# Kernel tuning notes

Measured on AMD Instinct MI355X. Metric: run time of the kernel, lower is better.

The kernel has to match this reference:

```python
"""Hybrid bidirectional encoder block (DEPTH layers, parallel head groups).

Per layer:
  mixing sub-layer: adaLN-modulated pre-RMSNorm -> ONE combined input projection whose
  columns are partitioned into [Fourier group | query heads | key heads | value heads].
  Fourier group: 8 channel groups of 64; real part of the 2-D DFT over (positions, group
  channels) followed by a per-group linear map (FNet style).
  Attention group: 8 query heads / 2 kv heads (GQA), QK RMS-norm, windowed (+-128 tokens)
  attention in banded 128-query blocks, T5 relative-position bias (table shared by all
  layers) and a learned per-head sink logit.
  Head-group outputs are concatenated -> ONE output projection -> adaLN gate -> residual.
  channel sub-layer: adaLN-modulated pre-RMSNorm -> expert-choice routed SwiGLU MoE
  (16 experts, each picks its top-C tokens of its own sequence, C = 2*SEQ/16) -> adaLN gate
  -> residual.

Inputs: x (BATCH, SEQ, D_MODEL), c (BATCH, D_MODEL), parameters stacked over DEPTH except
the shared relative-bias table (N_BUCKETS, N_Q_HEADS).
Output: (BATCH, SEQ, D_MODEL).
"""
import math
import jax, jax.numpy as jnp
from jax import lax

D_MODEL = 1024
BATCH = 32
SEQ = 2048
DEPTH = 1

HEAD_DIM = 64
MIX_WIDTH = D_MODEL
ATTN_WIDTH = MIX_WIDTH // 2
FOURIER_WIDTH = MIX_WIDTH - ATTN_WIDTH
N_FOURIER_GROUPS = FOURIER_WIDTH // HEAD_DIM
N_Q_HEADS = ATTN_WIDTH // HEAD_DIM
Q_PER_KV = 4
N_KV_HEADS = N_Q_HEADS // Q_PER_KV
KV_WIDTH = N_KV_HEADS * HEAD_DIM
IN_PROJ_WIDTH = FOURIER_WIDTH + ATTN_WIDTH + 2 * KV_WIDTH
WINDOW = 128
BLOCK = 128
N_BUCKETS = 32
MAX_DISTANCE = 128
N_EXPERTS = 16
CAPACITY_FACTOR = 2
D_EXPERT = 1024
N_ADA = 6
EPS = 1e-6


def rmsnorm(x, g):
    xf = x.astype(jnp.float32)
    y = xf * lax.rsqrt(jnp.mean(xf * xf, axis=-1, keepdims=True) + EPS)
    return (y * g.astype(jnp.float32)).astype(x.dtype)


def t5_bucket(rel):
    """Bidirectional T5 bucket of rel = key_pos - query_pos (int32)."""
    half = N_BUCKETS // 2
    max_exact = half // 2
    ret = jnp.where(rel > 0, half, 0)
    n = jnp.abs(rel)
    nf = jnp.maximum(n, 1).astype(jnp.float32)
    large = max_exact + (jnp.log(nf / max_exact) / math.log(MAX_DISTANCE / max_exact)
                         * (half - max_exact)).astype(jnp.int32)
    large = jnp.minimum(large, half - 1)
    return ret + jnp.where(n < max_exact, n, large)


def fourier_mix(u, w_f, b_f):
    B, S, _ = u.shape
    ug = u.reshape(B, S, N_FOURIER_GROUPS, HEAD_DIM).astype(jnp.float32)
    mixed = jnp.fft.fft2(ug, axes=(1, 3), norm="ortho").real.astype(u.dtype)
    y = jnp.einsum('bsgc,gcd->bsgd', mixed, w_f) + b_f
    return y.reshape(B, S, FOURIER_WIDTH)


def windowed_gqa(q, k, v, rel_bias, sink):
    B, S = q.shape[:2]
    nb = S // BLOCK
    span = BLOCK + 2 * WINDOW
    pad = ((0, 0), (WINDOW, WINDOW), (0, 0), (0, 0))
    kp = jnp.pad(k, pad)
    vp = jnp.pad(v, pad)
    rel = jnp.arange(span)[None, :] - WINDOW - jnp.arange(BLOCK)[:, None]
    bias = rel_bias[t5_bucket(rel)].astype(jnp.float32)
    bias = bias.transpose(2, 0, 1).reshape(N_KV_HEADS, Q_PER_KV, BLOCK, span)
    band = jnp.abs(rel) <= WINDOW
    sink_l = sink.astype(jnp.float32).reshape(N_KV_HEADS, Q_PER_KV, 1, 1)
    scale = HEAD_DIM ** -0.5

    def one_block(i):
        start = i * BLOCK
        qb = lax.dynamic_slice_in_dim(q, start, BLOCK, axis=1)
        kb = lax.dynamic_slice_in_dim(kp, start, span, axis=1)
        vb = lax.dynamic_slice_in_dim(vp, start, span, axis=1)
        kpos = start - WINDOW + jnp.arange(span)
        valid = band & ((kpos >= 0) & (kpos < S))[None, :]
        logits = jnp.einsum('bqkrd,bjkd->bkrqj', qb, kb).astype(jnp.float32) * scale + bias
        logits = jnp.where(valid, logits, -jnp.inf)
        m = jnp.maximum(jnp.max(logits, axis=-1, keepdims=True), sink_l)
        p = jnp.exp(logits - m)
        denom = jnp.sum(p, axis=-1, keepdims=True) + jnp.exp(sink_l - m)
        return jnp.einsum('bkrqj,bjkd->bqkrd', (p / denom).astype(vb.dtype), vb)

    outs = lax.map(one_block, jnp.arange(nb))
    return outs.transpose(1, 0, 2, 3, 4, 5).reshape(B, S, ATTN_WIDTH)


def expert_choice_moe(h, w_router, w_gate, w_up, w_down):
    B, S, D = h.shape
    cap = CAPACITY_FACTOR * S // N_EXPERTS
    aff = jax.nn.softmax(jnp.einsum('bsd,de->bse', h, w_router).astype(jnp.float32), axis=-1)
    g, idx = lax.top_k(aff.transpose(0, 2, 1), cap)
    xin = jax.vmap(lambda hb, ib: hb[ib])(h, idx)
    a = jnp.einsum('becd,edf->becf', xin, w_gate)
    u = jnp.einsum('becd,edf->becf', xin, w_up)
    y = jnp.einsum('becf,efd->becd', jax.nn.silu(a) * u, w_down)
    y = y * g[..., None].astype(y.dtype)
    return jax.vmap(lambda yb, ib: jnp.zeros((S, D), yb.dtype)
                    .at[ib.reshape(-1)].add(yb.reshape(-1, D)))(y, idx)


def setup_inputs(seed: int = 0) -> dict:
    key = jax.random.key(seed)
    ks = jax.random.split(key, 18)
    f32 = jnp.float32
    nrm = lambda k, shape, s: jax.random.normal(k, shape, f32) * s
    L, D = DEPTH, D_MODEL
    return {
        "x": nrm(ks[0], (BATCH, SEQ, D), 1.0),
        "c": nrm(ks[1], (BATCH, D), 1.0),
        "rel_bias": nrm(ks[2], (N_BUCKETS, N_Q_HEADS), 0.5),
        "w_ada": nrm(ks[3], (L, D, N_ADA * D), 0.5 * D ** -0.5),
        "b_ada": nrm(ks[4], (L, N_ADA * D), 0.02),
        "norm_mix_g": 1.0 + nrm(ks[5], (L, D), 0.02),
        "norm_ffn_g": 1.0 + nrm(ks[6], (L, D), 0.02),
        "w_in": nrm(ks[7], (L, D, IN_PROJ_WIDTH), D ** -0.5),
        "w_fourier": nrm(ks[8], (L, N_FOURIER_GROUPS, HEAD_DIM, HEAD_DIM), HEAD_DIM ** -0.5),
        "b_fourier": nrm(ks[9], (L, N_FOURIER_GROUPS, HEAD_DIM), 0.02),
        "q_norm_g": 1.0 + nrm(ks[10], (L, HEAD_DIM), 0.02),
        "k_norm_g": 1.0 + nrm(ks[11], (L, HEAD_DIM), 0.02),
        "sink": nrm(ks[12], (L, N_Q_HEADS), 1.0),
        "w_out": nrm(ks[13], (L, MIX_WIDTH, D), MIX_WIDTH ** -0.5),
        "w_router": nrm(ks[14], (L, D, N_EXPERTS), D ** -0.5),
        "w_gate": nrm(ks[15], (L, N_EXPERTS, D, D_EXPERT), D ** -0.5),
        "w_up": nrm(ks[16], (L, N_EXPERTS, D, D_EXPERT), D ** -0.5),
        "w_down": nrm(ks[17], (L, N_EXPERTS, D_EXPERT, D), D_EXPERT ** -0.5),
    }


def reference(x, c, rel_bias, w_ada, b_ada, norm_mix_g, norm_ffn_g, w_in, w_fourier,
              b_fourier, q_norm_g, k_norm_g, sink, w_out, w_router, w_gate, w_up, w_down):
    B, S, _ = x.shape
    split_cols = [FOURIER_WIDTH, FOURIER_WIDTH + ATTN_WIDTH, FOURIER_WIDTH + ATTN_WIDTH + KV_WIDTH]
    c_act = jax.nn.silu(c)
    for l in range(DEPTH):
        mod = jnp.einsum('bd,de->be', c_act, w_ada[l]) + b_ada[l]
        sh1, sc1, g1, sh2, sc2, g2 = [m[:, None, :] for m in jnp.split(mod, N_ADA, axis=-1)]

        h = rmsnorm(x, norm_mix_g[l]) * (1.0 + sc1) + sh1
        proj = jnp.einsum('bsd,de->bse', h, w_in[l])
        u_f, q, k, v = jnp.split(proj, split_cols, axis=-1)
        q = rmsnorm(q.reshape(B, S, N_KV_HEADS, Q_PER_KV, HEAD_DIM), q_norm_g[l])
        k = rmsnorm(k.reshape(B, S, N_KV_HEADS, HEAD_DIM), k_norm_g[l])
        v = v.reshape(B, S, N_KV_HEADS, HEAD_DIM)
        y_f = fourier_mix(u_f, w_fourier[l], b_fourier[l])
        y_a = windowed_gqa(q, k, v, rel_bias, sink[l])
        mixed = jnp.einsum('bse,ed->bsd', jnp.concatenate([y_f, y_a], axis=-1), w_out[l])
        x = x + g1 * mixed

        h2 = rmsnorm(x, norm_ffn_g[l]) * (1.0 + sc2) + sh2
        x = x + g2 * expert_choice_moe(h2, w_router[l], w_gate[l], w_up[l], w_down[l])
    return x
```

## Files before the change

kernel.hip:

```cpp
#include <hip/hip_runtime.h>
#include <cstdio>
#include <cstdint>

#define LAS __attribute__((address_space(3)))
#define GAS __attribute__((address_space(1)))
typedef unsigned short bf16;
typedef unsigned v4u __attribute__((ext_vector_type(4)));
typedef unsigned v2u __attribute__((ext_vector_type(2)));
typedef float f32x4 __attribute__((ext_vector_type(4)));
typedef short bf16x8 __attribute__((ext_vector_type(8)));

constexpr int NB = 32, SEQ = 2048, DM = 1024, MTOK = NB * SEQ;
constexpr int NPROJ = 1280, FW = 512, KOUT = 1024;
constexpr int NEXP = 16, CAP = 256, DEXP = 1024, NPAIR = NB * NEXP, NSLOT = NPAIR * CAP;
constexpr int NADA = 6 * DM;
constexpr float EPS = 1e-6f;
constexpr float LOG2E = 1.4426950408889634f;

constexpr size_t MiB = 1u << 20;
constexpr size_t WS_CTL = 0, CTL_BYTES = 1 * MiB;
constexpr size_t WS_MOD = 1 * MiB;
constexpr size_t WS_MAT = 1 * MiB + 896 * 1024;
constexpr size_t WS_MBT = 1 * MiB + 960 * 1024;
constexpr size_t WS_WIN = 2 * MiB;
// ... 70 lines not shown
    const float* w_ada = a->in[I_WADA]; const float* b_ada = a->in[I_BADA];
    const int wave = tid >> 6, lane = tid & 63, kk = lane >> 5, j = lane & 31;
    for (int it = blockIdx.x; it < 256; it += G) {
        const int col0 = it * 24;
        float acc[32];
#pragma unroll
        for (int b = 0; b < 32; ++b) acc[b] = 0.f;
        if (j < 24) {
#pragma unroll 1
            for (int hf = 0; hf < 4; ++hf) {
                float w[16];
#pragma unroll
                for (int i = 0; i < 16; ++i) w[i] = w_ada[(size_t)(wave * 128 + 2 * (hf * 16 + i) + kk) * NADA + col0 + j];
#pragma unroll
                for (int i = 0; i < 16; ++i) { const int k = wave * 128 + 2 * (hf * 16 + i) + kk;
#pragma unroll
                    for (int b4 = 0; b4 < 8; ++b4) { const f32x4 cv = *(const LAS f32x4*)(cs + k * 32 + 4 * b4); acc[4 * b4] += cv.x * w[i]; acc[4 * b4 + 1] += cv.y * w[i]; acc[4 * b4 + 2] += cv.z * w[i]; acc[4 * b4 + 3] += cv.w * w[i]; }
                    asm volatile("" ::: "memory"); }
            }
        }
        __syncthreads();
        LAS float* part = (LAS float*)lds;
        if (j < 24) {
#pragma unroll
            for (int b = 0; b < 32; ++b) part[((wave * 2 + kk) * 32 + b) * 24 + j] = acc[b]; }
        __syncthreads();
        for (int o = tid; o < 768; o += NTHR) { const int bb = o / 24, jj = o % 24; float s = b_ada[col0 + jj];
            for (int p = 0; p < 16; ++p) s += part[(p * 32 + bb) * 24 + jj];
            MOD[bb * NADA + col0 + jj] = s; }
        __syncthreads();
        if (it + G < 256) { p0_fill_cs(c, cs, tid); __syncthreads(); }
    }
}
__device__ __forceinline__ void p0_item_load(const float* src, int N, int lane, f32x4 (&v)[16]) {
#pragma unroll
    for (int i = 0; i < 16; ++i) v[i] = __builtin_nontemporal_load((const f32x4*)(src + (size_t)(4 * i + (lane >> 4)) * N + 4 * (lane & 15)));
}
__device__ __forceinline__ void p0_item_to_lds(const f32x4 (&v)[16], LAS float* scr, int lane) {
#pragma unroll
    for (int i = 0; i < 16; ++i) { const int kk = 4 * i + (lane >> 4); *(LAS f32x4*)(scr + kk * 64 + 4 * ((lane & 15) ^ (kk >> 3))) = v[i]; }
    asm volatile("s_waitcnt lgkmcnt(0)" ::: "memory");
}
__device__ __forceinline__ void p0_item_bf16(const f32x4 (&v)[16], bf16* WT, int ldk, int drow0, int hi_off, LAS float* scr, int k0, int lane) {
    p0_item_to_lds(v, scr, lane);
    const int c = lane & 7;
#pragma unroll
    for (int j = 0; j < 8; ++j) { const int n = (lane >> 3) + 8 * j; float e[8];
#pragma unroll
        for (int t = 0; t < 8; ++t) e[t] = scr[(8 * c + t) * 64 + 4 * ((n >> 2) ^ c) + (n & 3)];
        v4u o; o.x = pk2(e[0], e[1]); o.y = pk2(e[2], e[3]); o.z = pk2(e[4], e[5]); o.w = pk2(e[6], e[7]);
        *(v4u*)(WT + (size_t)(drow0 + (n & 31) + hi_off * (n >> 5)) * ldk + k0 + 8 * c) = o; }
    asm volatile("s_waitcnt lgkmcnt(0)" ::: "memory");
}
__device__ __forceinline__ void p0_item_fp8(const f32x4 (&v)[16], unsigned char* WT, int drow0, LAS float* scr, int k0, int lane) {
    p0_item_to_lds(v, scr, lane);
    const int n = lane;
#pragma unroll
    for (int c = 0; c < 8; c += 2) { float e[16];
#pragma unroll
        for (int t = 0; t < 16; ++t) { const int k = 8 * c + t; e[t] = scr[k * 64 + 4 * ((n >> 2) ^ (k >> 3)) + (n & 3)] * W8S; }
        v4u o; o.x = pk4_fp8(e[0], e[1], e[2], e[3]); o.y = pk4_fp8(e[4], e[5], e[6], e[7]); o.z = pk4_fp8(e[8], e[9], e[10], e[11]); o.w = pk4_fp8(e[12], e[13], e[14], e[15]);
        *(v4u*)(WT + (size_t)(drow0 + n) * 1024 + k0 + 8 * c) = o; }
    asm volatile("s_waitcnt lgkmcnt(0)" ::: "memory");
}
__device__ __forceinline__ void p0_maps(KArgs a, LAS unsigned char* lds, int tid, int G) {
    LAS float* wf = (LAS float*)lds;
    LAS float* ct = wf + 4096;
    LAS float* st = ct + 64;
    bf16* MAT = (bf16*)(a->ws + WS_MAT); bf16* MBT = (bf16*)(a->ws + WS_MBT);
    const float* w_f = a->in[I_WF];
    const float scale = 0.0027621358640099515f;
    for (int g = blockIdx.x; g < 8; g += G) {
        for (int i = tid; i < 4096; i += NTHR) wf[i] = w_f[g * 4096 + i];
        if (tid < 64) { ct[tid] = cospif((float)tid / 32.f); st[tid] = sinpif((float)tid / 32.f); }
        __syncthreads();
        for (int o = tid; o < 4096; o += NTHR) { const int d = o >> 6, c = o & 63; float sc = 0.f, ss = 0.f;
            for (int m = 0; m < 64; ++m) { const float w = wf[m * 64 + d]; const int ph = (m * c) & 63; sc += ct[ph] * w; ss += st[ph] * w; }
            MAT[g * 4096 + o] = (bf16)f2bf(sc * scale); MBT[g * 4096 + o] = (bf16)f2bf(-ss * scale); }
        __syncthreads();
    }
}
__device__ __forceinline__ void p0_rest(KArgs a, LAS unsigned char* lds, int tid, int wave, int lane, int vcu, int G) {
    LAS float* scr = (LAS float*)(lds + wave * 16384);
    const int gw = vcu * NWAVES + wave, NGW = G * NWAVES;
    bf16* WIN_T = (bf16*)(a->ws + WS_WIN); bf16* WOUT_T = (bf16*)(a->ws + WS_WOUT); unsigned char* WGU = a->ws + WS_WGU; unsigned char* WD = a->ws + WS_WD;
    constexpr int I_A = 16 * 20, I_B = 16 * 16, I_E = 16 * 16;
    constexpr int NITEMS = I_A + I_B + 16 * 3 * I_E;
    auto src_of = [&](int it, const float*& src, int& N) { int r = it;
        if (r < I_A) { const int kb = r / 20, nb = r % 20; N = NPROJ; src = a->in[I_WIN] + (size_t)(kb * 64) * NPROJ + nb * 64; return; }
        r -= I_A;
        if (r < I_B) { const int kb = r / 16, nb = r % 16; N = DM; src = a->in[I_WOUT] + (size_t)(kb * 64) * DM + nb * 64; return; }
        r -= I_B;
        const int e = r / (3 * I_E), r2 = r % (3 * I_E), which = r2 / I_E, r3 = r2 % I_E, kb = r3 / 16, nb = r3 % 16;
        if (which == 0) { N = DEXP; src = a->in[I_WG] + (size_t)e * DM * DEXP + (size_t)(kb * 64) * DEXP + nb * 64; }
        else if (which == 1) { N = DEXP; src = a->in[I_WU] + (size_t)e * DM * DEXP + (size_t)(kb * 64) * DEXP + nb * 64; }
        else { N = DM; src = a->in[I_WD] + (size_t)e * DEXP * DM + (size_t)(kb * 64) * DM + nb * 64; } };
    f32x4 cur[16], nxt[16];
    { const float* src; int N; if (gw < NITEMS) { src_of(gw, src, N); p0_item_load(src, N, lane, cur); } }
    for (int it = gw; it < NITEMS; it += NGW) {
        if (it + NGW < NITEMS) { const float* src; int N; src_of(it + NGW, src, N); p0_item_load(src, N, lane, nxt); }
        int r = it;
        if (r < I_A) { const int kb = r / 20, nb = r % 20, n0 = nb * 64;
            const int t = n0 >> 8, hh = (n0 & 255) >> 6, drow = 256 * t + 32 * hh;
            p0_item_bf16(cur, WIN_T, DM, drow, 128, scr, kb * 64, lane); }
        else if (r < I_A + I_B) { r -= I_A; const int kb = r / 16, nb = r % 16; p0_item_bf16(cur, WOUT_T, KOUT, nb * 64, 32, scr, kb * 64, lane); }
        else { r -= I_A + I_B;
            const int e = r / (3 * I_E), r2 = r % (3 * I_E), which = r2 / I_E, r3 = r2 % I_E, kb = r3 / 16, nb = r3 % 16, n0 = nb * 64;
            if (which == 2) p0_item_fp8(cur, WD + (size_t)e * 1024 * 1024, n0, scr, kb * 64, lane);
            else p0_item_fp8(cur, WGU + (size_t)e * 2048 * 1024, 256 * (n0 >> 7) + 128 * which + (n0 & 127), scr, kb * 64, lane); }
#pragma unroll
        for (int i = 0; i < 16; ++i) cur[i] = nxt[i];
    }
    bf16* T = (bf16*)(a->ws + WS_T);
    for (int r = gw; r < 2048; r += NGW) {
#pragma unroll
        for (int i2 = 0; i2 < 2; ++i2) { const int s0 = i2 * 512 + lane * 8; float v[8];
#pragma unroll
            for (int j = 0; j < 8; ++j) { const int sp = s0 + j;
                v[j] = (r < 1024) ? cospif((float)((r * sp) & 2047) / 1024.f) : sinpif((float)(((r - 1024) * sp) & 2047) / 1024.f); }
            v4u o; o.x = pk2(v[0], v[1]); o.y = pk2(v[2], v[3]); o.z = pk2(v[4], v[5]); o.w = pk2(v[6], v[7]);
            *(v4u*)(T + (size_t)r * 1024 + s0) = o; }
    }
}

__device__ __forceinline__ void ld_row_f32(const float* p, int lane, f32x4 (&v)[4]) {
    v[0] = __builtin_nontemporal_load((const f32x4*)(p + 8 * lane)); v[1] = __builtin_nontemporal_load((const f32x4*)(p + 8 * lane + 4)); v[2] = __builtin_nontemporal_load((const f32x4*)(p + 512 + 8 * lane)); v[3] = __builtin_nontemporal_load((const f32x4*)(p + 512 + 8 * lane + 4)); }
__device__ __forceinline__ void ld_row_f32c(const float* p, int lane, f32x4 (&v)[4]) {
    v[0] = *(const f32x4*)(p + 8 * lane); v[1] = *(const f32x4*)(p + 8 * lane + 4); v[2] = *(const f32x4*)(p + 512 + 8 * lane); v[3] = *(const f32x4*)(p + 512 + 8 * lane + 4); }
__device__ __forceinline__ void ld_row_bf(const bf16* p, int lane, v4u (&d)[2]) { d[0] = __builtin_nontemporal_load((const v4u*)(p + 8 * lane)); d[1] = __builtin_nontemporal_load((const v4u*)(p + 512 + 8 * lane)); }
__device__ __forceinline__ void add_bf(f32x4 (&v)[4], const v4u (&d)[2]) {
#pragma unroll
    for (int h = 0; h < 2; ++h) { v[2 * h].x += bf2f(d[h].x & 0xffffu); v[2 * h].y += bf2f(d[h].x >> 16); v[2 * h].z += bf2f(d[h].y & 0xffffu); v[2 * h].w += bf2f(d[h].y >> 16);
        v[2 * h + 1].x += bf2f(d[h].z & 0xffffu); v[2 * h + 1].y += bf2f(d[h].z >> 16); v[2 * h + 1].z += bf2f(d[h].w & 0xffffu); v[2 * h + 1].w += bf2f(d[h].w >> 16); } }
__device__ __forceinline__ void st_row_bf(bf16* p, int lane, const f32x4 (&v)[4]) {
#pragma unroll
    for (int h = 0; h < 2; ++h) { v4u w; w.x = pk2(v[2 * h].x, v[2 * h].y); w.y = pk2(v[2 * h].z, v[2 * h].w); w.z = pk2(v[2 * h + 1].x, v[2 * h + 1].y); w.w = pk2(v[2 * h + 1].z, v[2 * h + 1].w); __builtin_nontemporal_store(w, (v4u*)(p + 512 * h + 8 * lane)); } }
__device__ __forceinline__ void st_row_bf_plain(bf16* p, int lane, const f32x4 (&v)[4]) {
#pragma unroll
    for (int h = 0; h < 2; ++h) { v4u w; w.x = pk2(v[2 * h].x, v[2 * h].y); w.y = pk2(v[2 * h].z, v[2 * h].w); w.z = pk2(v[2 * h + 1].x, v[2 * h + 1].y); w.w = pk2(v[2 * h + 1].z, v[2 * h + 1].w); *(v4u*)(p + 512 * h + 8 * lane) = w; } }
__device__ __forceinline__ void ld_row_fp8(const unsigned char* p, int lane, v2u (&d)[2]) { d[0] = __builtin_nontemporal_load((const v2u*)(p + 8 * lane)); d[1] = __builtin_nontemporal_load((const v2u*)(p + 512 + 8 * lane)); }
__device__ __forceinline__ void add_fp8(f32x4 (&v)[4], const v2u (&d)[2]) {
    typedef float f2 __attribute__((ext_vector_type(2)));
#pragma unroll
    for (int h = 0; h < 2; ++h) { const f2 a = __builtin_amdgcn_cvt_pk_f32_fp8((int)d[h].x, false), b = __builtin_amdgcn_cvt_pk_f32_fp8((int)d[h].x, true), c = __builtin_amdgcn_cvt_pk_f32_fp8((int)d[h].y, false), e = __builtin_amdgcn_cvt_pk_f32_fp8((int)d[h].y, true);
// ... 285 lines not shown
            asm volatile("s_waitcnt vmcnt(0)" ::: "memory");
        }
    }
    __syncthreads();
}

#ifndef PG8_ALIGN_EPI
#define PG8_ALIGN_EPI 1
#endif
namespace pg8 {
constexpr int BM = 256, BK = 64, HALF = 128, HTB = HALF * BK * 2, STAGE_BYTES = 8 * HTB, NXCD = 8, WGM = 8;
constexpr int UTAB_OFF = 147456 + 1024, MAXU = 24;
__host__ __device__ __forceinline__ int lds_byte(int r, int c) { const int st = (r >> 4) * 2 + (c >> 5), rr = r & 15, cc = c & 31, ob = rr * 64 + cc * 2; return st * 1024 + (ob ^ (((ob >> 9) & 1) << 5)); }
__host__ __device__ __forceinline__ void stage_rc(int b, int& R, int& C) { const int st = b / 1024, sb = b % 1024, swz = sb ^ (((sb >> 9) & 1) << 5); R = (st >> 1) * 16 + swz / 64; C = (st & 1) * 32 + (swz % 64) / 2; }
__host__ __device__ __forceinline__ int perm32(int rho) { const int n = rho >> 4, i = rho & 15; return 8 * (i >> 2) + 4 * n + (i & 3); }
typedef int v8i __attribute__((ext_vector_type(8))); typedef int v4i __attribute__((ext_vector_type(4)));
__device__ __forceinline__ v8i cat8(bf16x8 lo, bf16x8 hi) { return __builtin_shufflevector(__builtin_bit_cast(v4i, lo), __builtin_bit_cast(v4i, hi), 0, 1, 2, 3, 4, 5, 6, 7); }
struct Unit { int pm, pn; };
struct StaticOrder {
    int nM, nN, nwg, G, c;
    __device__ void init(int M, int N, int G_, int c_) { nM = M / BM; nN = N / BM; nwg = nM * nN; G = G_; c = c_; }
    __device__ bool next(int i, Unit& u) const {
        const long L = (long)i * G + c; if (L >= nwg) return false;
        int wgid = (int)L; { const int q = nwg / NXCD, r = nwg % NXCD, xcd = wgid % NXCD, off = wgid / NXCD; wgid = (xcd < r ? xcd * (q + 1) : r * (q + 1) + (xcd - r) * q) + off; }
        const int nig = WGM * nN, gid = wgid / nig, fm = gid * WGM, gsz = (nM - fm) < WGM ? (nM - fm) : WGM;
        u.pm = fm + ((wgid % nig) % gsz); u.pn = (wgid % nig) / gsz; return true;
    }
};
template <class Epi, class Prob>
__device__ __forceinline__ void gemm_phase(LAS unsigned char* lds, const Prob& P, const Epi& E, const int wid) {
    const int lane = lane_fresh(), tid = wid * 64 + lane, wr = wid >> 2, wc = wid & 3, fr = lane & 15, fq = lane >> 4;
    constexpr bool F8 = Prob::FP8;
    constexpr int KB = F8 ? 1024 : 2048, nt = KB / 128;
    constexpr bool GA = Prob::GATHER; constexpr bool B16 = Prob::B16;
    constexpr size_t rstepB = (size_t)(B16 ? 128 : 64) * KB, hstepB = (size_t)(B16 ? 8 : HALF) * KB;
    unsigned voB, voA; int gR0; unsigned gC2; const size_t rstep64 = (size_t)64 * KB;
    { int R0, C0; stage_rc(tid * 16, R0, C0); voA = (unsigned)(R0 * KB + C0 * 2); gR0 = R0; gC2 = (unsigned)C0 * 2u;
      const int Rb0 = B16 ? 64 * (R0 >> 5) + 16 * ((R0 & 15) >> 2) + 4 * ((R0 >> 4) & 1) + (R0 & 3) : (R0 & ~31) + perm32(R0 & 31); voB = (unsigned)(Rb0 * KB + C0 * 2); }
    const size_t kstep = (size_t)(BK * 2), hstep = (size_t)HALF * KB;
    const unsigned ldsw = (unsigned)wid * 1024u;
    const int aoff = lds_byte(wr * 64 + fr, fq * 8), boff = lds_byte(wc * 32 + fr, fq * 8);
#define PG8_SA(b, h) (((b) * 2 + (h)) * HTB)
#define PG8_SB(b, h) ((4 + (b) * 2 + (h)) * HTB)
#define PG8_STAGE2(bufoff, gbase, vo0, vo1) do { \
        __builtin_amdgcn_global_load_lds((const unsigned*)((const char*)(gbase) + (vo0)), (LAS unsigned*)(lds + (bufoff) + ldsw), 16, 0, 0); \
        __builtin_amdgcn_global_load_lds((const unsigned*)((const char*)(gbase) + (vo1)), (LAS unsigned*)(lds + (bufoff) + ldsw + 8192), 16, 0, 0); } while (0)
#define PG8_STAGE(bufoff, gbase, vo) do { \
        __builtin_amdgcn_global_load_lds((const unsigned*)((const char*)(gbase) + (vo)), (LAS unsigned*)(lds + (bufoff) + ldsw), 16, 0, 0); \
        __builtin_amdgcn_global_load_lds((const unsigned*)((const char*)(gbase) + rstep64 + (vo)), (LAS unsigned*)(lds + (bufoff) + ldsw + 8192), 16, 0, 0); } while (0)
#define PG8_STAGEB(bufoff, gbase) do { \
        __builtin_amdgcn_global_load_lds((const unsigned*)((const char*)(gbase) + (voB)), (LAS unsigned*)(lds + (bufoff) + ldsw), 16, 0, 0); \
        __builtin_amdgcn_global_load_lds((const unsigned*)((const char*)(gbase) + rstepB + (voB)), (LAS unsigned*)(lds + (bufoff) + ldsw + 8192), 16, 0, 0); } while (0)
#define PG8_GOFF(UIX, h) do { if constexpr (GA) { const LAS unsigned* _gp = P.goff + (UIX) * 256 + (h) * 128 + gR0; go0 = _gp[0]; go1 = _gp[64]; } } while (0)
#define PG8_STAGE_A(bufoff, gbase, UIX, h) do { if constexpr (GA) { const unsigned _v0 = go0 + gC2, _v1 = go1 + gC2; PG8_STAGE2(bufoff, gbase, _v0, _v1); } \
        else { PG8_STAGE(bufoff, (gbase) + (size_t)(h) * hstep, voA); } } while (0)
#define PG8_LDA(dst, b, h) do { _Pragma("unroll") for (int m = 0; m < 4; ++m) { const bf16x8 lo_ = *(const LAS bf16x8*)(lds + PG8_SA(b, h) + aoff + m * 2048), hi_ = *(const LAS bf16x8*)(lds + PG8_SA(b, h) + aoff + m * 2048 + 1024); \
        if constexpr (F8) dst##8[m] = cat8(lo_, hi_); else { dst[m][0] = lo_; dst[m][1] = hi_; } } } while (0)
#define PG8_LDB(dst, b, h) do { _Pragma("unroll") for (int n = 0; n < 2; ++n) { const bf16x8 lo_ = *(const LAS bf16x8*)(lds + PG8_SB(b, h) + boff + n * 2048), hi_ = *(const LAS bf16x8*)(lds + PG8_SB(b, h) + boff + n * 2048 + 1024); \
        if constexpr (F8) dst##8[n] = cat8(lo_, hi_); else { dst[n][0] = lo_; dst[n][1] = hi_; } } } while (0)
#define PG8_MMA(ai, bj, At, Bt) do { __builtin_amdgcn_s_setprio(1); _Pragma("unroll") for (int m = 0; m < 4; ++m) _Pragma("unroll") for (int n = 0; n < 2; ++n) { \
        if constexpr (F8) asm volatile("v_mfma_f32_16x16x128_f8f6f4 %0, %1, %2, %0" : "+v"(acc[ai][bj][m][n]) : "v"(Bt##8[n]), "v"(At##8[m])); \
        else { _Pragma("unroll") for (int k = 0; k < 2; ++k) acc[ai][bj][m][n] = __builtin_amdgcn_mfma_f32_16x16x32_bf16(Bt[n][k], At[m][k], acc[ai][bj][m][n], 0, 0, 0); } } \
        __builtin_amdgcn_s_setprio(0); } while (0)
#define PG8_WAIT_V(n) asm volatile("s_waitcnt vmcnt(" #n ")" ::: "memory")
#define PG8_WAIT_L(n) asm volatile("s_waitcnt lgkmcnt(" #n ")" ::: "memory")
#define PG8_BAR __builtin_amdgcn_s_barrier()
#define PG8_SCHED __builtin_amdgcn_sched_barrier(0)
#define PG8_BODY(VA1, VAX) do { \
            PG8_GOFF(VA1, 1); PG8_LDB(B0, 0, 0); PG8_LDB(B1, 0, 1); PG8_SCHED; PG8_LDA(At, 0, 0); PG8_STAGE_A(PG8_SA(1, 1), a1, VA1, 1); \
            PG8_WAIT_V(8); PG8_WAIT_L(0); PG8_BAR; PG8_MMA(0, 0, At, B0); PG8_MMA(0, 1, At, B1); PG8_BAR; PG8_SCHED; \
            PG8_GOFF(VAX, 0); PG8_LDA(At, 0, 1); PG8_STAGEB(PG8_SB(0, 0), b2); PG8_STAGEB(PG8_SB(0, 1), b2 + hstepB); PG8_STAGE_A(PG8_SA(0, 0), a2, VAX, 0); \
            PG8_WAIT_V(8); PG8_WAIT_L(0); PG8_BAR; PG8_MMA(1, 0, At, B0); PG8_MMA(1, 1, At, B1); PG8_BAR; PG8_SCHED; \
            PG8_GOFF(VAX, 1); PG8_LDB(B0, 1, 0); PG8_LDB(B1, 1, 1); PG8_SCHED; PG8_LDA(At, 1, 0); PG8_STAGE_A(PG8_SA(0, 1), a2, VAX, 1); \
            PG8_WAIT_V(8); PG8_WAIT_L(0); PG8_BAR; PG8_MMA(0, 0, At, B0); PG8_MMA(0, 1, At, B1); PG8_BAR; PG8_SCHED; \
            PG8_GOFF(VAX, 0); PG8_LDA(At, 1, 1); PG8_STAGEB(PG8_SB(1, 0), b3); PG8_STAGEB(PG8_SB(1, 1), b3 + hstepB); PG8_STAGE_A(PG8_SA(1, 0), a3, VAX, 0); \
            PG8_WAIT_V(8); PG8_WAIT_L(0); PG8_BAR; PG8_MMA(1, 0, At, B0); PG8_MMA(1, 1, At, B1); PG8_BAR; PG8_SCHED; } while (0)
    LAS int* utab = (LAS int*)(lds + UTAB_OFF);
    if (tid <= MAXU) { Unit t; const bool ok = (tid < MAXU) && P.next(tid, t); utab[tid] = ok ? (t.pm | (t.pn << 16)) : -1; }
    __syncthreads();
    Unit cur, nxt; nxt.pm = 0; nxt.pn = 0; int ui = 0;
    { const int e = __builtin_amdgcn_readfirstlane(utab[0]); if (e < 0) return; cur.pm = e & 0xffff; cur.pn = e >> 16; }
    f32x4 acc[2][2][4][2];
#pragma unroll
    for (int a = 0; a < 2; ++a)
#pragma unroll
        for (int b = 0; b < 2; ++b)
#pragma unroll
            for (int m = 0; m < 4; ++m)
#pragma unroll
                for (int n = 0; n < 2; ++n) acc[a][b][m][n] = (f32x4){0.f, 0.f, 0.f, 0.f};
    bf16x8 At[4][2], B0[2][2], B1[2][2]; v8i At8[4], B08[2], B18[2];
    const char* cA = P.a_base(cur); const char* cB = P.b_base(cur);
    unsigned go0 = 0u, go1 = 0u;
    PG8_STAGEB(PG8_SB(0, 0), cB); PG8_STAGEB(PG8_SB(0, 1), cB + hstepB); PG8_GOFF(0, 0); PG8_STAGE_A(PG8_SA(0, 0), cA, 0, 0); PG8_GOFF(0, 1); PG8_STAGE_A(PG8_SA(0, 1), cA, 0, 1);
    if (wr == 1) PG8_BAR;
    PG8_WAIT_V(2); PG8_BAR;
    PG8_STAGEB(PG8_SB(1, 0), cB + kstep); PG8_GOFF(0, 0); PG8_STAGE_A(PG8_SA(1, 0), cA + kstep, 0, 0); PG8_STAGEB(PG8_SB(1, 1), cB + hstepB + kstep);
    PG8_WAIT_V(6); PG8_BAR;
    for (;;) {
        const int en = __builtin_amdgcn_readfirstlane(utab[ui + 1]); const bool has_next = en >= 0; nxt.pm = en & 0xffff; nxt.pn = (en >> 16) & 0xffff;
        const char* nA = has_next ? P.a_base(nxt) : cA; const char* nB = has_next ? P.b_base(nxt) : cB;
        int ntr = nt - 2; asm volatile("" : "+s"(ntr));
#pragma nounroll
        for (int t = 0; t < ntr; t += 2) {
            const char* a1 = cA + (size_t)(t + 1) * kstep;
            const char* a2 = cA + (size_t)(t + 2) * kstep; const char* b2 = cB + (size_t)(t + 2) * kstep;
            const char* a3 = a2 + kstep; const char* b3 = b2 + kstep;
            PG8_BODY(ui, ui);
        }
        {
            const char* a1 = cA + (size_t)(nt - 1) * kstep;
            const char* a2 = nA; const char* b2 = nB; const char* a3 = a2 + kstep; const char* b3 = b2 + kstep;
            const int uin = has_next ? ui + 1 : ui;
            PG8_BODY(ui, uin);
        }
        if constexpr (F8) asm volatile("s_nop 15\n\ts_nop 15" ::: "memory");
        if (PG8_ALIGN_EPI) { if (wr == 0) PG8_BAR; }
        { const int le = lane_fresh(); E(acc, cur, wr, wc, le & 15, le >> 4, ui); }
        if (!has_next) break;
#pragma unroll
        for (int a = 0; a < 2; ++a)
#pragma unroll
            for (int b = 0; b < 2; ++b)
#pragma unroll
                for (int m = 0; m < 4; ++m)
#pragma unroll
                    for (int n = 0; n < 2; ++n) acc[a][b][m][n] = (f32x4){0.f, 0.f, 0.f, 0.f};
        cur = nxt; cA = nA; cB = nB; ++ui;
        if (PG8_ALIGN_EPI) { if (wr == 1) PG8_BAR; }
    }
    PG8_WAIT_V(0);
    if (!PG8_ALIGN_EPI) { if (wr == 0) PG8_BAR; }
    PG8_BAR;
#undef PG8_BODY
#undef PG8_SA
#undef PG8_SB
#undef PG8_STAGE
#undef PG8_STAGE2
#undef PG8_STAGEB
#undef PG8_STAGE_A
#undef PG8_GOFF
#undef PG8_LDA
#undef PG8_LDB
#undef PG8_MMA
#undef PG8_WAIT_V
#undef PG8_WAIT_L
#undef PG8_BAR
#undef PG8_SCHED
}
}

struct PbPlain : pg8::StaticOrder {
    const bf16* A; const bf16* Bt; int K;
    __device__ __forceinline__ const char* a_base(const pg8::Unit& u) const { return (const char*)(A + (size_t)u.pm * 256 * K); }
    __device__ __forceinline__ const char* b_base(const pg8::Unit& u) const { return (const char*)(Bt + (size_t)u.pn * 256 * K); }
    static constexpr bool GATHER = false, FP8 = false, B16 = false; LAS const unsigned* goff;
};
constexpr int GOFF_OFF = 131072;
__device__ __forceinline__ int pair_token(int t, int r) { if (r < 128) return 128 * t + r; const int sp = 128 * t + r - 128; return sp == 0 ? 1024 : SEQ - sp; }
struct PbDft {
    const bf16* T; const bf16* ET; const bf16* OT; int K, G, c; LAS const unsigned* goff;
    static constexpr bool GATHER = false, FP8 = false, B16 = false;
    __device__ __forceinline__ bool next(int i, pg8::Unit& u) const { const int L = (i >> 1) * G + c; if (L >= 256) return false; u.pm = (L >> 6) + 4 * (i & 1); u.pn = L & 63; return true; }
    __device__ __forceinline__ const char* a_base(const pg8::Unit& u) const { return (const char*)(T + (size_t)u.pm * 256 * K); }
    __device__ __forceinline__ const char* b_base(const pg8::Unit& u) const { return (const char*)((u.pm < 4 ? ET : OT) + (size_t)u.pn * 256 * K); }
};

struct PbMoe1 {
    const unsigned char* H2; const unsigned char* WGU; LAS const unsigned* goff; int K, G, c;
    __device__ __forceinline__ bool next(int i, pg8::Unit& u) const { const int L = i * G + c; if (L >= NPAIR * 8) return false;
        const int e = L >> 8, w = L & 255, x = w & 7, j = w >> 3, b = (j >> 3) * 8 + x; u.pm = b * 16 + e; u.pn = j & 7; return true; }
    __device__ __forceinline__ const char* a_base(const pg8::Unit&) const { return (const char*)H2; }
    __device__ __forceinline__ const char* b_base(const pg8::Unit& u) const { return (const char*)(WGU + ((size_t)(u.pm & 15) * 2048 + u.pn * 256) * 1024); }
    static constexpr bool GATHER = true, FP8 = true, B16 = false;
};
struct PbMoe2 {
    const unsigned char* ACT; const unsigned char* WD; int K, G, c;
    __device__ __forceinline__ bool next(int i, pg8::Unit& u) const { const int L = i * G + c; if (L >= NPAIR * 4) return false;
        const int e = L >> 7, w = L & 127, x = w & 7, j = w >> 3, b = (j >> 2) * 8 + x; u.pm = b * 16 + e; u.pn = j & 3; return true; }
    __device__ __forceinline__ const char* a_base(const pg8::Unit& u) const { return (const char*)(ACT + (size_t)u.pm * 256 * 1024); }
    __device__ __forceinline__ const char* b_base(const pg8::Unit& u) const { return (const char*)(WD + ((size_t)(u.pm & 15) * 1024 + u.pn * 256) * 1024); }
    static constexpr bool GATHER = false, FP8 = true, B16 = true; LAS const unsigned* goff;
};
typedef f32x4 AccT[2][2][4][2];
__device__ __forceinline__ v4u pack8(const f32x4& a, const f32x4& b) { v4u w; w.x = pk2(a.x, a.y); w.y = pk2(a.z, a.w); w.z = pk2(b.x, b.y); w.w = pk2(b.z, b.w); return w; }
struct EpiInProj { LAS unsigned char* lds;
    __device__ __forceinline__ void operator()(const AccT& acc, const pg8::Unit& u, int wr, int wc, int fr, int fq, int) const {
        KArgs ka = kargs(); unsigned char* ws = ka->ws;
        bf16* ET = (bf16*)(ws + WS_ET); bf16* OT = (bf16*)(ws + WS_OT); float* U1024 = (float*)(ws + WS_U1024); const bf16* MAT = (const bf16*)(ws + WS_MAT); const bf16* MBT = (const bf16*)(ws + WS_MBT);
        bf16* Q = (bf16*)(ws + WS_Q); bf16* Kb = (bf16*)(ws + WS_K); bf16* V = (bf16*)(ws + WS_V); const float* qg = ka->in[I_QG]; const float* kg = ka->in[I_KG];
        const int b = u.pm >> 3, t = u.pm & 7;
        if (u.pn < 2) {
            const int gg = 4 * u.pn + wc;
            const bf16* ma = MAT + gg * 4096 + fr * 64 + 8 * fq; const bf16* mb = MBT + gg * 4096 + fr * 64 + 8 * fq;
            bf16x8 fa[4][2], fb[4][2];
#pragma unroll
            for (int db = 0; db < 4; ++db) { fa[db][0] = *(const bf16x8*)(ma + db * 1024); fa[db][1] = *(const bf16x8*)(ma + db * 1024 + 32); fb[db][0] = *(const bf16x8*)(mb + db * 1024); fb[db][1] = *(const bf16x8*)(mb + db * 1024 + 32); }
            LAS unsigned short* tile = (LAS unsigned short*)(lds + GOFF_OFF + 8192 + (wr * 4 + wc) * 1024);
            const int l64 = fr + 16 * fq, dd = l64 >> 2, chn = l64 & 3;
#pragma unroll
            for (int mp = 0; mp < 2; ++mp) {
                bf16x8 ef[2][2], of[2][2], uf[2];
#pragma unroll
                for (int mm = 0; mm < 2; ++mm) { const int m = 2 * mp + mm; const bool tok0 = (t == 0 && wr == 0 && m == 0 && fr == 0);
#pragma unroll
                    for (int bj = 0; bj < 2; ++bj) { f32x4 e0 = acc[0][bj][m][0] + acc[1][bj][m][0], e1 = acc[0][bj][m][1] + acc[1][bj][m][1], o0 = acc[0][bj][m][0] - acc[1][bj][m][0], o1 = acc[0][bj][m][1] - acc[1][bj][m][1];
                        if (tok0) { e0 = acc[0][bj][m][0]; e1 = acc[0][bj][m][1]; o0 = (f32x4){0.f, 0.f, 0.f, 0.f}; o1 = o0; }
                        ef[mm][bj] = __builtin_bit_cast(bf16x8, pack8(e0, e1)); of[mm][bj] = __builtin_bit_cast(bf16x8, pack8(o0, o1));
                        if (m == 0) uf[bj] = __builtin_bit_cast(bf16x8, pack8(acc[1][bj][0][0], acc[1][bj][0][1])); } }
#pragma unroll
                for (int db = 0; db < 4; ++db) {
                    f32x4 em[2], om[2];
#pragma unroll
                    for (int mm = 0; mm < 2; ++mm) { em[mm] = (f32x4){0.f, 0.f, 0.f, 0.f}; om[mm] = em[mm];
                        em[mm] = __builtin_amdgcn_mfma_f32_16x16x32_bf16(fa[db][0], ef[mm][0], em[mm], 0, 0, 0); em[mm] = __builtin_amdgcn_mfma_f32_16x16x32_bf16(fa[db][1], ef[mm][1], em[mm], 0, 0, 0);
// ... 64 lines not shown
    }
};
struct EpiOut {
    __device__ __forceinline__ void operator()(const AccT& acc, const pg8::Unit& u, int wr, int wc, int fr, int fq, int) const {
        KArgs ka = kargs(); unsigned char* ws = ka->ws; bf16* DELTA = (bf16*)(ws + WS_DELTA);
        const int row0 = u.pm * 256 + wr * 64 + fr, b = row0 / SEQ, col0 = u.pn * 256 + wc * 32 + 8 * fq;
        const float* g1p = (const float*)(ws + WS_MOD) + b * NADA + 2 * DM + col0;
#pragma unroll
        for (int bj = 0; bj < 2; ++bj) { const f32x4 ga = *(const f32x4*)(g1p + bj * 128), gb = *(const f32x4*)(g1p + bj * 128 + 4);
#pragma unroll
            for (int ai = 0; ai < 2; ++ai)
#pragma unroll
                for (int m = 0; m < 4; ++m) { const unsigned off = (unsigned)(row0 + ai * 128 + m * 16) * DM + col0;
                    __builtin_nontemporal_store(pack8(ga * acc[ai][bj][m][0], gb * acc[ai][bj][m][1]), (v4u*)(DELTA + off + bj * 128)); } }
    }
};
__device__ __forceinline__ float silu_mul(float g, float u) { return g * u * __builtin_amdgcn_rcpf(1.f + __builtin_amdgcn_exp2f(-LOG2E * g)); }
struct EpiSwiGLU { static constexpr bool SPLIT = false;
    __device__ __forceinline__ void operator()(const AccT& acc, const pg8::Unit& u, int wr, int wc, int fr, int fq, int) const {
        unsigned char* ACT = kargs()->ws + WS_ACT;
#pragma unroll
        for (int ai = 0; ai < 2; ++ai)
#pragma unroll
            for (int mp = 0; mp < 2; ++mp) { v2u w[2];
#pragma unroll
                for (int mm = 0; mm < 2; ++mm) { const int m = 2 * mp + mm; f32x4 o[2];
#pragma unroll
                    for (int n = 0; n < 2; ++n) { const f32x4 g = acc[ai][0][m][n] * W8I, up = acc[ai][1][m][n] * W8I;
#pragma unroll
                        for (int j = 0; j < 4; ++j) o[n][j] = silu_mul(g[j], up[j]); }
                    w[mm].x = pk4_fp8(o[0].x, o[0].y, o[0].z, o[0].w); w[mm].y = pk4_fp8(o[1].x, o[1].y, o[1].z, o[1].w); }
                const v2u sx = __builtin_amdgcn_permlane16_swap(w[0].x, w[1].x, false, false), sy = __builtin_amdgcn_permlane16_swap(w[0].y, w[1].y, false, false);
                v4u ov; ov.x = sx[0]; ov.y = sy[0]; ov.z = sx[1]; ov.w = sy[1];
                unsigned char* rowp = ACT + (unsigned)(((unsigned)u.pm * 256u + (unsigned)(ai * 128 + wr * 64 + (2 * mp + (fq & 1)) * 16 + fr)) * DEXP + u.pn * 128 + wc * 32 + 16 * (fq >> 1));
                __builtin_nontemporal_store(ov, (v4u*)rowp); }
    }
};
struct EpiY { static constexpr bool SPLIT = false; LAS const float* gate;
    __device__ __forceinline__ void operator()(const AccT& acc, const pg8::Unit& u, int wr, int wc, int fr, int fq, int ui) const {
        unsigned char* YB = kargs()->ws + WS_YB;
#pragma unroll
        for (int ai = 0; ai < 2; ++ai)
#pragma unroll
            for (int m = 0; m < 4; ++m) { const int rl = ai * 128 + wr * 64 + m * 16 + fr; const float gt = gate[ui * 256 + rl]; unsigned char* rowp = YB + (unsigned)(((unsigned)u.pm * 256u + (unsigned)rl) * DM + u.pn * 256 + wc * 64 + 16 * fq);
                const f32x4 v0 = acc[ai][0][m][0] * gt, v1 = acc[ai][0][m][1] * gt, v2 = acc[ai][1][m][0] * gt, v3 = acc[ai][1][m][1] * gt; v4u w;
                w.x = pk4_fp8(v0.x, v0.y, v0.z, v0.w); w.y = pk4_fp8(v1.x, v1.y, v1.z, v1.w); w.z = pk4_fp8(v2.x, v2.y, v2.z, v2.w); w.w = pk4_fp8(v3.x, v3.y, v3.z, v3.w);
                __builtin_nontemporal_store(w, (v4u*)rowp); }
    }
};

typedef float f32x16 __attribute__((ext_vector_type(16)));
constexpr int AT_KL = 0, AT_KSTRIDE = 144;
constexpr int AT_VT = 384 * 144, AT_VSTRIDE = 776;
constexpr int AT_TB = AT_VT + 64 * 776;
__device__ __forceinline__ void attn_phase(KArgs a, LAS unsigned char* lds, int tid, int wave, int lane, int G) {
    const bf16* Q = (const bf16*)(a->ws + WS_Q); const bf16* Kb = (const bf16*)(a->ws + WS_K); const bf16* V = (const bf16*)(a->ws + WS_V); bf16* Y = (bf16*)(a->ws + WS_Y);
    LAS float* TB = (LAS float*)(lds + AT_TB);
    for (int i = tid; i < 8 * 257; i += NTHR) { const int h = i / 257, ii = i % 257; TB[h * 260 + ii] = a->in[I_RELB][t5_bucket(ii - 128) * 8 + h] * 8.f; }
    const int l31 = lane & 31, hh = lane >> 5;
    const float c1 = 0.125f * LOG2E;
    for (int it = blockIdx.x; it < NB * 2 * 4; it += G) {
        const int b = it >> 3, kh = (it >> 2) & 1, qs0 = (it & 3) * 512;
        __syncthreads();
        for (int c = tid; c < 3072; c += NTHR) { const int r = c >> 3, ch = c & 7, key = qs0 - 128 + r; v4u val = {0u, 0u, 0u, 0u};
            if (key >= 0 && key < SEQ) val = *(const v4u*)(Kb + ((size_t)b * SEQ + key) * 128 + kh * 64 + ch * 8);
            *(LAS v4u*)(lds + AT_KL + r * AT_KSTRIDE + ch * 16) = val; }
        for (int c = tid; c < 1536; c += NTHR) { const int kp = c % 192, cd = c / 192, r = 2 * kp, key = qs0 - 128 + r; v4u v0 = {0u, 0u, 0u, 0u}, v1 = {0u, 0u, 0u, 0u};
// ... 227 lines not shown
```

Measured before the change: 1.355 ms.

## Store MoE activations in interleaved tile layout and drop weight-prep prefetch

The SwiGLU epilogue now writes the fp8 activation buffer in a tiled, interleaved layout of 32-row by 64-byte blocks. The second MoE GEMM reads its A operand with a matching address formula and a fixed 256-byte k-step (the AIL flag), so each staging load should fall in a contiguous region. Separately, the weight-transpose prep loop loses its register double-buffered prefetch of the next item, with load and transpose merged into single per-item functions. That lowers register pressure in the prep loop but exposes global load latency there.

New measurement: 1.348 ms. About the same (-0.5%).

```diff
diff --git a/kernel.hip b/kernel.hip
--- a/kernel.hip
+++ b/kernel.hip
@@ -126,28 +126,29 @@
         if (it + G < 256) { p0_fill_cs(c, cs, tid); __syncthreads(); }
     }
 }
-__device__ __forceinline__ void p0_item_load(const float* src, int N, int lane, f32x4 (&v)[16]) {
-#pragma unroll
-    for (int i = 0; i < 16; ++i) v[i] = __builtin_nontemporal_load((const f32x4*)(src + (size_t)(4 * i + (lane >> 4)) * N + 4 * (lane & 15)));
-}
-__device__ __forceinline__ void p0_item_to_lds(const f32x4 (&v)[16], LAS float* scr, int lane) {
+__device__ __forceinline__ void p0_transpose_item(const float* W, int N, bf16* WT, int ldk, int koff, int drow0, int hi_off, LAS float* scr, int k0, int n0, int lane) {
+    f32x4 v[16];
+#pragma unroll
+    for (int i = 0; i < 16; ++i) v[i] = __builtin_nontemporal_load((const f32x4*)(W + (size_t)(k0 + 4 * i + (lane >> 4)) * N + n0 + 4 * (lane & 15)));
 #pragma unroll
     for (int i = 0; i < 16; ++i) { const int kk = 4 * i + (lane >> 4); *(LAS f32x4*)(scr + kk * 64 + 4 * ((lane & 15) ^ (kk >> 3))) = v[i]; }
     asm volatile("s_waitcnt lgkmcnt(0)" ::: "memory");
-}
-__device__ __forceinline__ void p0_item_bf16(const f32x4 (&v)[16], bf16* WT, int ldk, int drow0, int hi_off, LAS float* scr, int k0, int lane) {
-    p0_item_to_lds(v, scr, lane);
     const int c = lane & 7;
 #pragma unroll
     for (int j = 0; j < 8; ++j) { const int n = (lane >> 3) + 8 * j; float e[8];
 #pragma unroll
         for (int t = 0; t < 8; ++t) e[t] = scr[(8 * c + t) * 64 + 4 * ((n >> 2) ^ c) + (n & 3)];
         v4u o; o.x = pk2(e[0], e[1]); o.y = pk2(e[2], e[3]); o.z = pk2(e[4], e[5]); o.w = pk2(e[6], e[7]);
-        *(v4u*)(WT + (size_t)(drow0 + (n & 31) + hi_off * (n >> 5)) * ldk + k0 + 8 * c) = o; }
+        *(v4u*)(WT + (size_t)(drow0 + (n & 31) + hi_off * (n >> 5)) * ldk + koff + k0 + 8 * c) = o; }
     asm volatile("s_waitcnt lgkmcnt(0)" ::: "memory");
 }
-__device__ __forceinline__ void p0_item_fp8(const f32x4 (&v)[16], unsigned char* WT, int drow0, LAS float* scr, int k0, int lane) {
-    p0_item_to_lds(v, scr, lane);
+__device__ __forceinline__ void p0_transpose_item_fp8(const float* W, int N, unsigned char* WT, int drow0, LAS float* scr, int k0, int n0, int lane) {
+    f32x4 v[16];
+#pragma unroll
+    for (int i = 0; i < 16; ++i) v[i] = __builtin_nontemporal_load((const f32x4*)(W + (size_t)(k0 + 4 * i + (lane >> 4)) * N + n0 + 4 * (lane & 15)));
+#pragma unroll
+    for (int i = 0; i < 16; ++i) { const int kk = 4 * i + (lane >> 4); *(LAS f32x4*)(scr + kk * 64 + 4 * ((lane & 15) ^ (kk >> 3))) = v[i]; }
+    asm volatile("s_waitcnt lgkmcnt(0)" ::: "memory");
     const int n = lane;
 #pragma unroll
     for (int c = 0; c < 8; c += 2) { float e[16];
@@ -180,30 +181,18 @@
     bf16* WIN_T = (bf16*)(a->ws + WS_WIN); bf16* WOUT_T = (bf16*)(a->ws + WS_WOUT); unsigned char* WGU = a->ws + WS_WGU; unsigned char* WD = a->ws + WS_WD;
     constexpr int I_A = 16 * 20, I_B = 16 * 16, I_E = 16 * 16;
     constexpr int NITEMS = I_A + I_B + 16 * 3 * I_E;
-    auto src_of = [&](int it, const float*& src, int& N) { int r = it;
-        if (r < I_A) { const int kb = r / 20, nb = r % 20; N = NPROJ; src = a->in[I_WIN] + (size_t)(kb * 64) * NPROJ + nb * 64; return; }
-        r -= I_A;
-        if (r < I_B) { const int kb = r / 16, nb = r % 16; N = DM; src = a->in[I_WOUT] + (size_t)(kb * 64) * DM + nb * 64; return; }
-        r -= I_B;
-        const int e = r / (3 * I_E), r2 = r % (3 * I_E), which = r2 / I_E, r3 = r2 % I_E, kb = r3 / 16, nb = r3 % 16;
-        if (which == 0) { N = DEXP; src = a->in[I_WG] + (size_t)e * DM * DEXP + (size_t)(kb * 64) * DEXP + nb * 64; }
-        else if (which == 1) { N = DEXP; src = a->in[I_WU] + (size_t)e * DM * DEXP + (size_t)(kb * 64) * DEXP + nb * 64; }
-        else { N = DM; src = a->in[I_WD] + (size_t)e * DEXP * DM + (size_t)(kb * 64) * DM + nb * 64; } };
-    f32x4 cur[16], nxt[16];
-    { const float* src; int N; if (gw < NITEMS) { src_of(gw, src, N); p0_item_load(src, N, lane, cur); } }
     for (int it = gw; it < NITEMS; it += NGW) {
-        if (it + NGW < NITEMS) { const float* src; int N; src_of(it + NGW, src, N); p0_item_load(src, N, lane, nxt); }
         int r = it;
         if (r < I_A) { const int kb = r / 20, nb = r % 20, n0 = nb * 64;
-            const int t = n0 >> 8, hh = (n0 & 255) >> 6, drow = 256 * t + 32 * hh;
-            p0_item_bf16(cur, WIN_T, DM, drow, 128, scr, kb * 64, lane); }
-        else if (r < I_A + I_B) { r -= I_A; const int kb = r / 16, nb = r % 16; p0_item_bf16(cur, WOUT_T, KOUT, nb * 64, 32, scr, kb * 64, lane); }
-        else { r -= I_A + I_B;
-            const int e = r / (3 * I_E), r2 = r % (3 * I_E), which = r2 / I_E, r3 = r2 % I_E, kb = r3 / 16, nb = r3 % 16, n0 = nb * 64;
-            if (which == 2) p0_item_fp8(cur, WD + (size_t)e * 1024 * 1024, n0, scr, kb * 64, lane);
-            else p0_item_fp8(cur, WGU + (size_t)e * 2048 * 1024, 256 * (n0 >> 7) + 128 * which + (n0 & 127), scr, kb * 64, lane); }
-#pragma unroll
-        for (int i = 0; i < 16; ++i) cur[i] = nxt[i];
+            const int t = n0 >> 8, hh = (n0 & 255) >> 6, drow = 256 * t + 32 * hh, hi = 128;
+            p0_transpose_item(a->in[I_WIN], NPROJ, WIN_T, DM, 0, drow, hi, scr, kb * 64, n0, lane); continue; }
+        r -= I_A;
+        if (r < I_B) { const int kb = r / 16, nb = r % 16; p0_transpose_item(a->in[I_WOUT], DM, WOUT_T, KOUT, 0, nb * 64, 32, scr, kb * 64, nb * 64, lane); continue; }
+        r -= I_B;
+        const int e = r / (3 * I_E), r2 = r % (3 * I_E), which = r2 / I_E, r3 = r2 % I_E, kb = r3 / 16, nb = r3 % 16, n0 = nb * 64;
+        if (which == 0) p0_transpose_item_fp8(a->in[I_WG] + (size_t)e * DM * DEXP, DEXP, WGU + (size_t)e * 2048 * 1024, 256 * (n0 >> 7) + (n0 & 127), scr, kb * 64, n0, lane);
+        else if (which == 1) p0_transpose_item_fp8(a->in[I_WU] + (size_t)e * DM * DEXP, DEXP, WGU + (size_t)e * 2048 * 1024, 256 * (n0 >> 7) + 128 + (n0 & 127), scr, kb * 64, n0, lane);
+        else p0_transpose_item_fp8(a->in[I_WD] + (size_t)e * DEXP * DM, DM, WD + (size_t)e * 1024 * 1024, n0, scr, kb * 64, n0, lane);
     }
     bf16* T = (bf16*)(a->ws + WS_T);
     for (int r = gw; r < 2048; r += NGW) {
@@ -555,12 +544,13 @@
     const int lane = lane_fresh(), tid = wid * 64 + lane, wr = wid >> 2, wc = wid & 3, fr = lane & 15, fq = lane >> 4;
     constexpr bool F8 = Prob::FP8;
     constexpr int KB = F8 ? 1024 : 2048, nt = KB / 128;
-    constexpr bool GA = Prob::GATHER; constexpr bool B16 = Prob::B16;
+    constexpr bool GA = Prob::GATHER; constexpr bool B16 = Prob::B16; constexpr bool AIL = Prob::AIL;
     constexpr size_t rstepB = (size_t)(B16 ? 128 : 64) * KB, hstepB = (size_t)(B16 ? 8 : HALF) * KB;
     unsigned voB, voA; int gR0; unsigned gC2; const size_t rstep64 = (size_t)64 * KB;
-    { int R0, C0; stage_rc(tid * 16, R0, C0); voA = (unsigned)(R0 * KB + C0 * 2); gR0 = R0; gC2 = (unsigned)C0 * 2u;
+    { int R0, C0; stage_rc(tid * 16, R0, C0); voA = (unsigned)(R0 * KB + C0 * 2);
+      if constexpr (AIL) { const int cb = C0 * 2; voA = (unsigned)((R0 >> 5) * 32768 + (R0 & 15) * 2048 + ((R0 >> 4) & 1) * 32 + (cb >> 5) * 64 + (cb & 31)); } gR0 = R0; gC2 = (unsigned)C0 * 2u;
       const int Rb0 = B16 ? 64 * (R0 >> 5) + 16 * ((R0 & 15) >> 2) + 4 * ((R0 >> 4) & 1) + (R0 & 3) : (R0 & ~31) + perm32(R0 & 31); voB = (unsigned)(Rb0 * KB + C0 * 2); }
-    const size_t kstep = (size_t)(BK * 2), hstep = (size_t)HALF * KB;
+    const size_t kstep = (size_t)(BK * 2), hstep = (size_t)HALF * KB, kstepA = AIL ? 256 : kstep;
     const unsigned ldsw = (unsigned)wid * 1024u;
     const int aoff = lds_byte(wr * 64 + fr, fq * 8), boff = lds_byte(wc * 32 + fr, fq * 8);
 #define PG8_SA(b, h) (((b) * 2 + (h)) * HTB)
@@ -618,7 +608,7 @@
     PG8_STAGEB(PG8_SB(0, 0), cB); PG8_STAGEB(PG8_SB(0, 1), cB + hstepB); PG8_GOFF(0, 0); PG8_STAGE_A(PG8_SA(0, 0), cA, 0, 0); PG8_GOFF(0, 1); PG8_STAGE_A(PG8_SA(0, 1), cA, 0, 1);
     if (wr == 1) PG8_BAR;
     PG8_WAIT_V(2); PG8_BAR;
-    PG8_STAGEB(PG8_SB(1, 0), cB + kstep); PG8_GOFF(0, 0); PG8_STAGE_A(PG8_SA(1, 0), cA + kstep, 0, 0); PG8_STAGEB(PG8_SB(1, 1), cB + hstepB + kstep);
+    PG8_STAGEB(PG8_SB(1, 0), cB + kstep); PG8_GOFF(0, 0); PG8_STAGE_A(PG8_SA(1, 0), cA + kstepA, 0, 0); PG8_STAGEB(PG8_SB(1, 1), cB + hstepB + kstep);
     PG8_WAIT_V(6); PG8_BAR;
     for (;;) {
         const int en = __builtin_amdgcn_readfirstlane(utab[ui + 1]); const bool has_next = en >= 0; nxt.pm = en & 0xffff; nxt.pn = (en >> 16) & 0xffff;
@@ -626,14 +616,14 @@
         int ntr = nt - 2; asm volatile("" : "+s"(ntr));
 #pragma nounroll
         for (int t = 0; t < ntr; t += 2) {
-            const char* a1 = cA + (size_t)(t + 1) * kstep;
-            const char* a2 = cA + (size_t)(t + 2) * kstep; const char* b2 = cB + (size_t)(t + 2) * kstep;
-            const char* a3 = a2 + kstep; const char* b3 = b2 + kstep;
+            const char* a1 = cA + (size_t)(t + 1) * kstepA;
+            const char* a2 = cA + (size_t)(t + 2) * kstepA; const char* b2 = cB + (size_t)(t + 2) * kstep;
+            const char* a3 = a2 + kstepA; const char* b3 = b2 + kstep;
             PG8_BODY(ui, ui);
         }
         {
-            const char* a1 = cA + (size_t)(nt - 1) * kstep;
-            const char* a2 = nA; const char* b2 = nB; const char* a3 = a2 + kstep; const char* b3 = b2 + kstep;
+            const char* a1 = cA + (size_t)(nt - 1) * kstepA;
+            const char* a2 = nA; const char* b2 = nB; const char* a3 = a2 + kstepA; const char* b3 = b2 + kstep;
             const int uin = has_next ? ui + 1 : ui;
             PG8_BODY(ui, uin);
         }
@@ -677,13 +667,13 @@
     const bf16* A; const bf16* Bt; int K;
     __device__ __forceinline__ const char* a_base(const pg8::Unit& u) const { return (const char*)(A + (size_t)u.pm * 256 * K); }
     __device__ __forceinline__ const char* b_base(const pg8::Unit& u) const { return (const char*)(Bt + (size_t)u.pn * 256 * K); }
-    static constexpr bool GATHER = false, FP8 = false, B16 = false; LAS const unsigned* goff;
+    static constexpr bool GATHER = false, FP8 = false, B16 = false, AIL = false; LAS const unsigned* goff;
 };
 constexpr int GOFF_OFF = 131072;
 __device__ __forceinline__ int pair_token(int t, int r) { if (r < 128) return 128 * t + r; const int sp = 128 * t + r - 128; return sp == 0 ? 1024 : SEQ - sp; }
 struct PbDft {
     const bf16* T; const bf16* ET; const bf16* OT; int K, G, c; LAS const unsigned* goff;
-    static constexpr bool GATHER = false, FP8 = false, B16 = false;
+    static constexpr bool GATHER = false, FP8 = false, B16 = false, AIL = false;
     __device__ __forceinline__ bool next(int i, pg8::Unit& u) const { const int L = (i >> 1) * G + c; if (L >= 256) return false; u.pm = (L >> 6) + 4 * (i & 1); u.pn = L & 63; return true; }
     __device__ __forceinline__ const char* a_base(const pg8::Unit& u) const { return (const char*)(T + (size_t)u.pm * 256 * K); }
     __device__ __forceinline__ const char* b_base(const pg8::Unit& u) const { return (const char*)((u.pm < 4 ? ET : OT) + (size_t)u.pn * 256 * K); }
@@ -695,7 +685,7 @@
         const int e = L >> 8, w = L & 255, x = w & 7, j = w >> 3, b = (j >> 3) * 8 + x; u.pm = b * 16 + e; u.pn = j & 7; return true; }
     __device__ __forceinline__ const char* a_base(const pg8::Unit&) const { return (const char*)H2; }
     __device__ __forceinline__ const char* b_base(const pg8::Unit& u) const { return (const char*)(WGU + ((size_t)(u.pm & 15) * 2048 + u.pn * 256) * 1024); }
-    static constexpr bool GATHER = true, FP8 = true, B16 = false;
+    static constexpr bool GATHER = true, FP8 = true, B16 = false, AIL = false;
 };
 struct PbMoe2 {
     const unsigned char* ACT; const unsigned char* WD; int K, G, c;
@@ -703,7 +693,7 @@
         const int e = L >> 7, w = L & 127, x = w & 7, j = w >> 3, b = (j >> 2) * 8 + x; u.pm = b * 16 + e; u.pn = j & 3; return true; }
     __device__ __forceinline__ const char* a_base(const pg8::Unit& u) const { return (const char*)(ACT + (size_t)u.pm * 256 * 1024); }
     __device__ __forceinline__ const char* b_base(const pg8::Unit& u) const { return (const char*)(WD + ((size_t)(u.pm & 15) * 1024 + u.pn * 256) * 1024); }
-    static constexpr bool GATHER = false, FP8 = true, B16 = true; LAS const unsigned* goff;
+    static constexpr bool GATHER = false, FP8 = true, B16 = true, AIL = true; LAS const unsigned* goff;
 };
 typedef f32x4 AccT[2][2][4][2];
 __device__ __forceinline__ v4u pack8(const f32x4& a, const f32x4& b) { v4u w; w.x = pk2(a.x, a.y); w.y = pk2(a.z, a.w); w.z = pk2(b.x, b.y); w.w = pk2(b.z, b.w); return w; }
@@ -834,7 +824,7 @@
                     w[mm].x = pk4_fp8(o[0].x, o[0].y, o[0].z, o[0].w); w[mm].y = pk4_fp8(o[1].x, o[1].y, o[1].z, o[1].w); }
                 const v2u sx = __builtin_amdgcn_permlane16_swap(w[0].x, w[1].x, false, false), sy = __builtin_amdgcn_permlane16_swap(w[0].y, w[1].y, false, false);
                 v4u ov; ov.x = sx[0]; ov.y = sy[0]; ov.z = sx[1]; ov.w = sy[1];
-                unsigned char* rowp = ACT + (unsigned)(((unsigned)u.pm * 256u + (unsigned)(ai * 128 + wr * 64 + (2 * mp + (fq & 1)) * 16 + fr)) * DEXP + u.pn * 128 + wc * 32 + 16 * (fq >> 1));
+                unsigned char* rowp = ACT + (unsigned)(((unsigned)u.pm * 8u + (unsigned)(ai * 4 + wr * 2 + mp)) * 32768u + (unsigned)fr * 2048u + (unsigned)(u.pn * 4 + wc) * 64u + (unsigned)(fq & 1) * 32u + 16u * (unsigned)(fq >> 1));
                 __builtin_nontemporal_store(ov, (v4u*)rowp); }
     }
 };
```
